# Kernel optimization log

Hardware: AMD Instinct MI355X
Metric: run time of the kernel (lower is better)

## Reference

```python
"""Two layers of a hybrid decoder trunk with parallel head groups (Hymba-style).

Each layer is one conditioned mixer sub-layer with sandwich RMSNorm:
  (shift, scale, gate) = silu(c) @ W_ada + b_ada                       c: (BATCH, D_MODEL)
  h = RMSNorm_pre(x) * (1 + scale) + shift                             x: (BATCH, SEQ, D_MODEL)
  [x_rnn | g_rnn | x_pool | g_pool] = h @ W_in                         single combined input projection
  y_rnn  = RG-LRU(causal depthwise conv4(x_rnn)) * silu(g_rnn)         8 heads x 128
  y_pool = LayerScale(blockdiag(trailing multi-scale mean(x_pool) - x_pool)) * silu(g_pool)
                                                                       4 groups x 256, windows 2/4/8/16
  y = concat(y_rnn, y_pool) @ W_out                                    single output projection
  x = x + gate * RMSNorm_post(y)
All mixing is causal. Output: (BATCH, SEQ, D_MODEL).
"""
import jax
import jax.numpy as jnp
from jax import lax

D_MODEL = 1024
BATCH = 8
SEQ = 4096
DEPTH = 2

D_RNN = D_MODEL
D_POOL = D_MODEL
D_MIX = D_RNN + D_POOL
N_RNN_HEADS = 8
RNN_HEAD_DIM = D_RNN // N_RNN_HEADS
CONV_WIDTH = 4
LRU_C = 8.0
POOL_WINDOWS = (2, 4, 8, 16)
N_POOL_GROUPS = len(POOL_WINDOWS)
POOL_GROUP_DIM = D_POOL // N_POOL_GROUPS
NORM_EPS = 1e-6


def rmsnorm(x, g):
    xf = x.astype(jnp.float32)
    y = xf * lax.rsqrt(jnp.mean(xf * xf, axis=-1, keepdims=True) + NORM_EPS)
    return (y * g.astype(jnp.float32)).astype(x.dtype)


def causal_depthwise_conv(x, w, b):
    y = lax.conv_general_dilated(
        x, w[:, None, :].astype(x.dtype), window_strides=(1,),
        padding=[(CONV_WIDTH - 1, 0)],
        dimension_numbers=("NWC", "WIO", "NWC"),
        feature_group_count=x.shape[-1])
    return y + b


def rg_lru(x, w_a, b_a, w_x, b_x, lam):
    B, S, _ = x.shape
    xh = x.reshape(B, S, N_RNN_HEADS, RNN_HEAD_DIM)
    r = jax.nn.sigmoid(jnp.einsum("bshi,hij->bshj", xh, w_a) + b_a).reshape(B, S, D_RNN)
    i = jax.nn.sigmoid(jnp.einsum("bshi,hij->bshj", xh, w_x) + b_x).reshape(B, S, D_RNN)
    log_a = -LRU_C * r.astype(jnp.float32) * jax.nn.softplus(-lam.astype(jnp.float32))
    a = jnp.exp(log_a)
    mult = jnp.sqrt(-jnp.expm1(2.0 * log_a))
    u = mult * (i * x).astype(jnp.float32)

    def step(h, inp):
        a_t, u_t = inp
        h = a_t * h + u_t
        return h, h

    h0 = jnp.zeros((B, D_RNN), jnp.float32)
    _, hs = lax.scan(step, h0, (jnp.swapaxes(a, 0, 1), jnp.swapaxes(u, 0, 1)))
    return jnp.swapaxes(hs, 0, 1).astype(x.dtype)


def multi_scale_pool(x, w, b, scale):
    B, S, _ = x.shape
    xg = x.reshape(B, S, N_POOL_GROUPS, POOL_GROUP_DIM).astype(jnp.float32)
    cs = jnp.cumsum(xg, axis=1)
    t = jnp.arange(S)
    means = []
    for g, win in enumerate(POOL_WINDOWS):
        csg = cs[:, :, g]
        lagged = jnp.pad(csg, ((0, 0), (win, 0), (0, 0)))[:, :S]
        count = jnp.minimum(t + 1, win).astype(jnp.float32)[None, :, None]
        means.append((csg - lagged) / count)
    pooled = (jnp.stack(means, axis=2) - xg).astype(x.dtype)
    y = jnp.einsum("bsgi,gij->bsgj", pooled, w) + b
    return y.reshape(B, S, D_POOL) * scale


def setup_inputs(seed: int = 0) -> dict:
    key = jax.random.key(seed)
    ks = jax.random.split(key, 24)
    f32 = jnp.float32
    nrm = lambda k, shape, s: jax.random.normal(k, shape, f32) * s
    L = DEPTH
    x = jax.random.normal(ks[0], (BATCH, SEQ, D_MODEL), f32)
    c = jax.random.normal(ks[1], (BATCH, D_MODEL), f32)
    ada_w = nrm(ks[2], (L, D_MODEL, 3 * D_MODEL), 0.5 * D_MODEL ** -0.5)
    ada_b = nrm(ks[3], (L, 3 * D_MODEL), 0.01)
    pre_norm_g = 1.0 + nrm(ks[4], (L, D_MODEL), 0.05)
    w_in = nrm(ks[5], (L, D_MODEL, 2 * D_MIX), D_MODEL ** -0.5)
    conv_w = nrm(ks[6], (L, CONV_WIDTH, D_RNN), CONV_WIDTH ** -0.5)
    conv_b = nrm(ks[7], (L, D_RNN), 0.01)
    gate_a_w = nrm(ks[8], (L, N_RNN_HEADS, RNN_HEAD_DIM, RNN_HEAD_DIM), RNN_HEAD_DIM ** -0.5)
    gate_a_b = nrm(ks[9], (L, N_RNN_HEADS, RNN_HEAD_DIM), 0.01)
    gate_x_w = nrm(ks[10], (L, N_RNN_HEADS, RNN_HEAD_DIM, RNN_HEAD_DIM), RNN_HEAD_DIM ** -0.5)
    gate_x_b = nrm(ks[11], (L, N_RNN_HEADS, RNN_HEAD_DIM), 0.01)
    a_c = jax.random.uniform(ks[12], (L, D_RNN), f32, 0.9, 0.999)
    a0 = a_c ** (1.0 / LRU_C)
    lru_lambda = jnp.log(a0) - jnp.log1p(-a0)
    pool_w = nrm(ks[13], (L, N_POOL_GROUPS, POOL_GROUP_DIM, POOL_GROUP_DIM), POOL_GROUP_DIM ** -0.5)
    pool_b = nrm(ks[14], (L, N_POOL_GROUPS, POOL_GROUP_DIM), 0.01)
    pool_scale = jax.random.uniform(ks[15], (L, D_POOL), f32, 0.5, 1.5)
    w_out = nrm(ks[16], (L, D_MIX, D_MODEL), D_MIX ** -0.5)
    post_norm_g = 1.0 + nrm(ks[17], (L, D_MODEL), 0.05)
    return {"x": x, "c": c, "ada_w": ada_w, "ada_b": ada_b, "pre_norm_g": pre_norm_g,
            "w_in": w_in, "conv_w": conv_w, "conv_b": conv_b,
            "gate_a_w": gate_a_w, "gate_a_b": gate_a_b, "gate_x_w": gate_x_w, "gate_x_b": gate_x_b,
            "lru_lambda": lru_lambda, "pool_w": pool_w, "pool_b": pool_b, "pool_scale": pool_scale,
            "w_out": w_out, "post_norm_g": post_norm_g}


def reference(x, c, ada_w, ada_b, pre_norm_g, w_in, conv_w, conv_b,
              gate_a_w, gate_a_b, gate_x_w, gate_x_b, lru_lambda,
              pool_w, pool_b, pool_scale, w_out, post_norm_g):
    c_act = jax.nn.silu(c)
    for l in range(DEPTH):
        mod = c_act @ ada_w[l] + ada_b[l]
        shift, scale, gate = jnp.split(mod, 3, axis=-1)
        h = rmsnorm(x, pre_norm_g[l]) * (1.0 + scale[:, None, :]) + shift[:, None, :]
        proj = h @ w_in[l]
        x_rnn, g_rnn, x_pool, g_pool = jnp.split(
            proj, [D_RNN, 2 * D_RNN, 2 * D_RNN + D_POOL], axis=-1)
        u = causal_depthwise_conv(x_rnn, conv_w[l], conv_b[l])
        y_rnn = rg_lru(u, gate_a_w[l], gate_a_b[l], gate_x_w[l], gate_x_b[l],
                       lru_lambda[l]) * jax.nn.silu(g_rnn)
        y_pool = multi_scale_pool(x_pool, pool_w[l], pool_b[l], pool_scale[l]) * jax.nn.silu(g_pool)
        y = jnp.concatenate([y_rnn, y_pool], axis=-1) @ w_out[l]
        x = x + gate[:, None, :] * rmsnorm(y, post_norm_g[l])
    return x
```

## Files before the change

kernel.hip:

```cpp
#include <hip/hip_runtime.h>
#include <hip/hip_cooperative_groups.h>
#include <cstdio>
#include <cstdint>
namespace cg = cooperative_groups;
__device__ __forceinline__ int opaque_tid() { int t = threadIdx.x; asm volatile("" : "+v"(t)); return t; }
#if defined(__HIP_DEVICE_COMPILE__)
#pragma clang attribute push (__attribute__((target("no-packed-fp32-ops"))), apply_to = function)
#endif
__device__ __forceinline__ float u2f(unsigned x) { return __builtin_bit_cast(float, x); }
__device__ __forceinline__ float i2f(int x) { return __builtin_bit_cast(float, x); }
__device__ __forceinline__ int f2i(float x) { return __builtin_bit_cast(int, x); }
__device__ __forceinline__ int lane_id_() { return (int)__builtin_amdgcn_mbcnt_hi(~0u, __builtin_amdgcn_mbcnt_lo(~0u, 0u)); }
__device__ __forceinline__ float shfl_xor_(float v, int o) { return i2f(__builtin_amdgcn_ds_bpermute((lane_id_() ^ o) << 2, f2i(v))); }
__device__ __forceinline__ float row_last_(float v) { return i2f(__builtin_amdgcn_ds_bpermute((lane_id_() | 15) << 2, f2i(v))); }
__device__ __forceinline__ void sync_threads_() { __builtin_amdgcn_fence(__ATOMIC_RELEASE, "workgroup"); __builtin_amdgcn_s_barrier(); __builtin_amdgcn_fence(__ATOMIC_ACQUIRE, "workgroup"); }
namespace pg8 {
#define PG8_LAS __attribute__((address_space(3)))
typedef unsigned short bf16_t;
typedef short bf16x8 __attribute__((ext_vector_type(8)));
typedef float f32x4 __attribute__((ext_vector_type(4)));
typedef unsigned u32x4 __attribute__((ext_vector_type(4)));
constexpr int BM = 256, BK = 64, HALF = 128, HTB = HALF * BK * 2  , STAGE_BYTES = 8 * HTB, NXCD = 8, WGM = 8;

__host__ __device__ __forceinline__ int lds_byte(int r, int c) { const int st = (r >> 4) * 2 + (c >> 5), rr = r & 15, cc = c & 31, ob = rr * 64 + cc * 2; return st * 1024 + (ob ^ (((ob >> 9) & 1) << 5)); }
// ... 102 lines not shown
        if (wr == 1) PG8_BAR;
        PG8_WAIT_V(4); PG8_BAR;
        PG8_STAGE(PG8_SB(1, 0), cB + kstep, voffB); PG8_STAGE(PG8_SA(1, 0), cA + kstep, voffA); PG8_STAGE(PG8_SB(1, 1), cB + hstep + kstep, voffB);
        PG8_WAIT_V(6); PG8_BAR;
    }
    for (;;) {
        const bool has_next = S.next(ui + 1, nxt);
        const char* nA = has_next ? (const char*)g.A + (size_t)nxt.pm * tstep : cA; const char* nB = has_next ? (const char*)g.Bt + (size_t)nxt.pn * tstep : cB;
        for (int t = 0; t < nt; t += 2) {
            const bool last = (t == nt - 2);
            const char* a1 = cA + (size_t)(t + 1) * kstep;
            const char* a2 = last ? nA : cA + (size_t)(t + 2) * kstep; const char* b2 = last ? nB : cB + (size_t)(t + 2) * kstep;
            const char* a3 = a2 + kstep; const char* b3 = b2 + kstep;
            if (last && has_next) S.a_ready(nxt);
            if constexpr (SP2) {
            PG8_LDB(B0, 0, 0); PG8_LDB(B1, 0, 1); PG8_SCHED; PG8_LDA(At, 0, 0); PG8_STAGE(PG8_SA(1, 1), a1 + hstep, voffA);
            PG8_WAIT_V(8); PG8_WAIT_L(0); PG8_BAR; PG8_MMA(0, 0, At, B0); PG8_MMA(0, 1, At, B1); PG8_BAR; PG8_SCHED;
            PG8_LDA(At, 0, 1); PG8_STAGE(PG8_SB(0, 0), b2, voffB); PG8_STAGE(PG8_SB(0, 1), b2 + hstep, voffB); PG8_STAGE(PG8_SA(0, 0), a2, voffA);
            PG8_WAIT_V(8); PG8_WAIT_L(0); PG8_BAR; PG8_MMA(1, 0, At, B0); PG8_MMA(1, 1, At, B1); PG8_BAR; PG8_SCHED;
            PG8_LDB(B0, 1, 0); PG8_LDB(B1, 1, 1); PG8_SCHED; PG8_LDA(At, 1, 0); PG8_STAGE(PG8_SA(0, 1), a2 + hstep, voffA);
            PG8_WAIT_V(8); PG8_WAIT_L(0); PG8_BAR; PG8_MMA(0, 0, At, B0); PG8_MMA(0, 1, At, B1); PG8_BAR; PG8_SCHED;
            PG8_LDA(At, 1, 1); PG8_STAGE(PG8_SB(1, 0), b3, voffB); PG8_STAGE(PG8_SB(1, 1), b3 + hstep, voffB); PG8_STAGE(PG8_SA(1, 0), a3, voffA);
            PG8_WAIT_V(8); PG8_WAIT_L(0); PG8_BAR; PG8_MMA(1, 0, At, B0); PG8_MMA(1, 1, At, B1); PG8_BAR; PG8_SCHED;
            } else {
            PG8_LDB(B0, 0, 0); PG8_SCHED; PG8_LDA(At, 0, 0); PG8_STAGE(PG8_SA(1, 1), a1 + hstep, voffA);
            PG8_WAIT_L(8); PG8_BAR; PG8_WAIT_L(0); PG8_MMA(0, 0, At, B0); PG8_BAR; PG8_SCHED;
            PG8_LDB(B1, 0, 1); PG8_STAGE(PG8_SB(0, 0), b2, voffB);
            PG8_BAR; PG8_WAIT_L(0); PG8_MMA(0, 1, At, B1); PG8_BAR;
            PG8_LDA(At, 0, 1); PG8_STAGE(PG8_SA(0, 0), a2, voffA);
            PG8_BAR; PG8_WAIT_L(0); PG8_MMA(1, 0, At, B0); PG8_BAR; PG8_SCHED;
            PG8_STAGE(PG8_SB(0, 1), b2 + hstep, voffB);
            PG8_WAIT_V(6); PG8_BAR; PG8_MMA(1, 1, At, B1); PG8_BAR;
            PG8_LDB(B0, 1, 0); PG8_SCHED; PG8_LDA(At, 1, 0); PG8_STAGE(PG8_SA(0, 1), a2 + hstep, voffA);
            PG8_WAIT_L(8); PG8_BAR; PG8_WAIT_L(0); PG8_MMA(0, 0, At, B0); PG8_BAR; PG8_SCHED;
            PG8_LDB(B1, 1, 1); PG8_STAGE(PG8_SB(1, 0), b3, voffB);
            PG8_BAR; PG8_WAIT_L(0); PG8_MMA(0, 1, At, B1); PG8_BAR;
            PG8_LDA(At, 1, 1); PG8_STAGE(PG8_SA(1, 0), a3, voffA);
            PG8_BAR; PG8_WAIT_L(0); PG8_MMA(1, 0, At, B0); PG8_BAR; PG8_SCHED;
            PG8_STAGE(PG8_SB(1, 1), b3 + hstep, voffB);
            PG8_WAIT_V(6); PG8_BAR; PG8_MMA(1, 1, At, B1); PG8_BAR;
            }
        }
        if constexpr (ALIGN_EPI) { if (wr == 0) PG8_BAR; }
        if constexpr (!Epi::AFTER_DRAIN) { E(acc, cur, wr, wc, fr, fq); S.done(cur); }
        if (!has_next) break;
#pragma unroll
        for (int a = 0; a < 2; ++a)
#pragma unroll
            for (int b = 0; b < 2; ++b)
#pragma unroll
                for (int m = 0; m < 4; ++m)
#pragma unroll
                    for (int n = 0; n < 2; ++n) acc[a][b][m][n] = (f32x4){0.f, 0.f, 0.f, 0.f};
        cur = nxt; cA = nA; cB = nB; ++ui;
        if constexpr (ALIGN_EPI) { if (wr == 1) PG8_BAR; }
    }
    PG8_WAIT_V(0);
    if constexpr (!ALIGN_EPI) { if (wr == 0) PG8_BAR; }
    PG8_BAR;
    if constexpr (Epi::AFTER_DRAIN) { E.fused(acc, cur, wr, wc, fr, fq, lds, wid, lane); S.done(cur); }
#undef PG8_SA
#undef PG8_SB
#undef PG8_STAGE
#undef PG8_LDA
#undef PG8_LDB
#undef PG8_MMA
#undef PG8_WAIT_V
#undef PG8_WAIT_L
#undef PG8_BAR
#undef PG8_SCHED
}
}
#ifndef PG8_SP2
#define PG8_SP2 true
#endif
#ifndef PG8_ALIGN
#define PG8_ALIGN true
#endif
#ifndef MK_N_LAUNCHES
#define MK_N_LAUNCHES 1
#endif

constexpr int NB = 8, SEQ = 4096, D = 1024, T = NB * SEQ, NPROJ = 4096, DMIX = 2048;
constexpr int NPH = 10;
constexpr float EPS = 1e-6f;
constexpr size_t MiB = 1u << 20;
constexpr size_t WS_WIN = 0, WS_WOUT = 16 * MiB, WS_GW = 24 * MiB, WS_PW = 25 * MiB, WS_MOD = 26 * MiB;
constexpr size_t WS_H = 32 * MiB, WS_YCAT = 96 * MiB, WS_PROJ = 224 * MiB, WS_Y = WS_PROJ, WS_U = WS_H, WS_END = 480 * MiB;
constexpr size_t WS_CTL = 28 * MiB, CTL_BYTES = 16384;
constexpr int LDS_BYTES = 147456, LDS_BST_OFF = 131072 + 64;

#define LAS __attribute__((address_space(3)))
typedef unsigned short bf16;
typedef float f32x4 __attribute__((ext_vector_type(4)));
typedef float f32x2 __attribute__((ext_vector_type(2)));
typedef unsigned u32x4 __attribute__((ext_vector_type(4)));
typedef unsigned u32x2 __attribute__((ext_vector_type(2)));
typedef short bf16x8 __attribute__((ext_vector_type(8)));

struct Args { const float* in[18]; float* out; unsigned char* ws; int ph_lo, ph_hi; };

__device__ __forceinline__ unsigned pk2(float lo, float hi) { return pg8::cvt_pk_bf16(lo, hi); }
__device__ __forceinline__ float bflo(unsigned w) { return u2f(w << 16); }
__device__ __forceinline__ float bfhi(unsigned w) { return u2f(w & 0xffff0000u); }
template <int CTRL> __device__ __forceinline__ float dpp_mov_(float v) { return i2f(__builtin_amdgcn_update_dpp(0, f2i(v), CTRL, 0xf, 0xf, true)); }
__device__ __forceinline__ float wave_sum(float v) {
    v += dpp_mov_<0xB1>(v);
    v += dpp_mov_<0x4E>(v);
    v += dpp_mov_<0x141>(v);
    v += dpp_mov_<0x140>(v);
    const float r0 = i2f(__builtin_amdgcn_readlane(f2i(v), 0)), r1 = i2f(__builtin_amdgcn_readlane(f2i(v), 16));
    const float r2 = i2f(__builtin_amdgcn_readlane(f2i(v), 32)), r3 = i2f(__builtin_amdgcn_readlane(f2i(v), 48));
    return (r0 + r1) + (r2 + r3);
}
__device__ __forceinline__ float sigmoidf_(float x) { return 1.0f / (1.0f + __expf(-x)); }
__device__ __forceinline__ float siluf_(float x) { return x / (1.0f + __expf(-x)); }

__device__ __forceinline__ void transpose_tile(const float* W, int K, int N, bf16* WT, LAS float* scr, int k0, int n0, int drow, int lane, float wscale = 1.0f) {
    {
        f32x4 v[8];
#pragma unroll
        for (int i = 0; i < 8; ++i) v[i] = *(const f32x4*)(W + (size_t)(k0 + (lane >> 3) + 8 * i) * N + n0 + (lane & 7) * 4);
#pragma unroll
        for (int i = 0; i < 8; ++i) { LAS float* d = scr + ((lane >> 3) + 8 * i) * 33 + (lane & 7) * 4; d[0] = v[i].x * wscale; d[1] = v[i].y * wscale; d[2] = v[i].z * wscale; d[3] = v[i].w * wscale; }
    }
    asm volatile("s_waitcnt lgkmcnt(0)" ::: "memory");
    const int c = lane & 7;
#pragma unroll
    for (int j = 0; j < 4; ++j) { const int n = (lane >> 3) + 8 * j; const LAS float* s = scr + (8 * c) * 33 + n;
        u32x4 o; o.x = pk2(s[0 * 33], s[1 * 33]); o.y = pk2(s[2 * 33], s[3 * 33]); o.z = pk2(s[4 * 33], s[5 * 33]); o.w = pk2(s[6 * 33], s[7 * 33]);
        *(u32x4*)(WT + (size_t)(drow + n) * K + k0 + 8 * c) = o; }
    asm volatile("s_waitcnt lgkmcnt(0)" ::: "memory");
}
__device__ __forceinline__ void transpose_item(const float* W, int K, int N, bf16* WT, LAS float* scr, int item, int lane) {
    const int nblk = N / 32, kb = item / nblk, nb = item % nblk;
    transpose_tile(W, K, N, WT, scr, 64 * kb, 32 * nb, 32 * nb, lane);
}

__device__ __forceinline__ void phase_prep(const Args& a, LAS unsigned char* lds) {
    const int tid = opaque_tid(), lane = tid & 63, wv = tid >> 6;
    const int G = gridDim.x;
    unsigned char* ws = a.ws;
    {
        LAS float* sc = (LAS float*)lds;
        LAS float* red = (LAS float*)(lds + 32768);
        const float* c = a.in[1]; const float* ada_w = a.in[2]; const float* ada_b = a.in[3];
        float* MOD = (float*)(ws + WS_MOD);
        if ((int)blockIdx.x < 192) {
            for (int i = tid; i < 8192; i += 512) sc[i] = siluf_(c[i]);
            sync_threads_();
            for (int unit = blockIdx.x; unit < 192; unit += G) {
                const int l = unit / 96, cb = (unit % 96) * 32, cl = tid & 31, ks = tid >> 5;
                const float* wp = ada_w + (size_t)l * 1024 * 3072 + (size_t)(ks * 64) * 3072 + cb + cl;
                float acc[8];
#pragma unroll
                for (int b = 0; b < 8; ++b) acc[b] = 0.f;
#pragma unroll 16
                for (int k = 0; k < 64; ++k) { const float w = wp[(size_t)k * 3072];
#pragma unroll
                    for (int b = 0; b < 8; ++b) acc[b] += sc[b * 1024 + ks * 64 + k] * w; }
#pragma unroll
                for (int b = 0; b < 8; ++b) red[(ks * 8 + b) * 32 + cl] = acc[b];
                sync_threads_();
                if (tid < 256) { const int b = tid >> 5; float s = 0.f;
#pragma unroll
                    for (int k2 = 0; k2 < 16; ++k2) s += red[(k2 * 8 + b) * 32 + cl];
// ... 108 lines not shown
        }
    }
}
#define XB_TMO      128
#define XB_XCNT(j)  (256  + 64 * (j))
#define XB_XSUB(j)  (1280 + 64 * (j))
#define XB_XGEN(j)  (2304 + 64 * (j))
#define XB_TOP      3328
#define XB_TOPGEN   3392
#define XCD_BAR_WORDS 3456
#define XB_SPIN_CAP (1u << 18)

__device__ __forceinline__ unsigned xb_ld(unsigned* p)              { return __hip_atomic_load(p, __ATOMIC_RELAXED, __HIP_MEMORY_SCOPE_AGENT); }
__device__ __forceinline__ unsigned xb_add(unsigned* p, unsigned v) { return __hip_atomic_fetch_add(p, v, __ATOMIC_RELAXED, __HIP_MEMORY_SCOPE_AGENT); }
__device__ __forceinline__ unsigned xb_xcc_id() { return (unsigned)__builtin_amdgcn_s_getreg((3 << 11) | 20) & 0xFu; }
#define XB_SPIN(cond, bar) do { unsigned _sp = 0; while (cond) { __builtin_amdgcn_s_sleep(1); \
    if ((++_sp & 255u) == 0u) { if (xb_ld(&(bar)[XB_TMO])) break; if (_sp > XB_SPIN_CAP) { xb_add(&(bar)[XB_TMO], 1u); break; } } } } while (0)

struct XcdBarrier {
    unsigned* bar; unsigned x;
    volatile LAS unsigned* st;
};

__device__ __forceinline__ XcdBarrier xcd_barrier_post(unsigned* bar, volatile LAS unsigned* st) {
    XcdBarrier b; b.bar = bar; b.x = xb_xcc_id(); b.st = st;
    if (threadIdx.x == 0) (void)xb_add(&bar[XB_XCNT(b.x)], 1u);
    return b;
}
__device__ __forceinline__ void xcd_barrier_complete(unsigned* bar, unsigned x, unsigned& nloc, unsigned& nx) {
    const unsigned G = gridDim.x * gridDim.y * gridDim.z;
    unsigned sum, cnt, mine, sp = 0u;
    for (;;) {
        sum = 0u; cnt = 0u; mine = 0u;
#pragma unroll
        for (unsigned j = 0; j < 16; ++j) { const unsigned c = xb_ld(&bar[XB_XCNT(j)]); sum += c; cnt += (c > 0u) ? 1u : 0u; mine = (j == x) ? c : mine; }
        if (sum == G) break;
        __builtin_amdgcn_s_sleep(1);
        if ((++sp & 255u) == 0u) { if (xb_ld(&bar[XB_TMO])) break; if (sp > XB_SPIN_CAP) { xb_add(&bar[XB_TMO], 1u); break; } }
    }
    nloc = mine > 0u ? mine : 1u; nx = cnt > 0u ? cnt : 1u;
}

__device__ __forceinline__ void xcd_barrier(const XcdBarrier& b) {
    asm volatile("s_waitcnt vmcnt(0)" ::: "memory");
    sync_threads_();
    if (threadIdx.x == 0) {
        unsigned* bar = b.bar;
        __builtin_amdgcn_s_waitcnt(0);
        unsigned nloc = b.st[0], nx = b.st[1];
        if (nloc == 0u) { xcd_barrier_complete(bar, b.x, nloc, nx); b.st[0] = nloc; b.st[1] = nx; }
        const unsigned old = xb_add(&bar[XB_XSUB(b.x)], 1u);
        const unsigned gen = old / nloc;
        if (old + 1u == (gen + 1u) * nloc) {
            __builtin_amdgcn_fence(__ATOMIC_RELEASE, "agent");
            asm volatile("s_waitcnt vmcnt(0)" ::: "memory");
            const unsigned og = xb_add(&bar[XB_TOP], 1u);
            const unsigned tg = og / nx;
            if (og + 1u == (tg + 1u) * nx) xb_add(&bar[XB_TOPGEN], 1u);
            else XB_SPIN(xb_ld(&bar[XB_TOPGEN]) == tg, bar);
            __builtin_amdgcn_fence(__ATOMIC_ACQUIRE, "agent");
            xb_add(&bar[XB_XGEN(b.x)], 1u);
            asm volatile("s_waitcnt vmcnt(0)" ::: "memory");
        } else {
            XB_SPIN(xb_ld(&bar[XB_XGEN(b.x)]) == gen, bar);
            __builtin_amdgcn_fence(__ATOMIC_ACQUIRE, "agent");
            asm volatile("s_waitcnt vmcnt(0)" ::: "memory");
        }
    }
    sync_threads_();
}

#define LDS_BARRIER() do { asm volatile("s_waitcnt lgkmcnt(0)" ::: "memory"); __builtin_amdgcn_s_barrier(); asm volatile("" ::: "memory"); } while (0)
constexpr int XROW = 272;
constexpr int CROW = 132;
constexpr int R_XT = 0, R_UT = 35840, R_AT = 70656, R_VT = 87552, R_EP = 104448, R_CWT = 105472, R_GT = 108032, R_YT = 116736;
template <int D> __device__ __forceinline__ float dpp_row_shr(float old, float src) {
    return i2f(__builtin_amdgcn_update_dpp(f2i(old), f2i(src), 0x110 | D, 0xf, 0xf, false)); }
__device__ __forceinline__ float softplus_small_(float e) { return (e < 0.03f) ? e * (1.0f + e * (-0.5f + e * (0.33333334f + e * (-0.25f + e * 0.2f)))) : __builtin_logf(1.0f + e); }
__device__ __forceinline__ float fast_sigmoid(float x) { return __builtin_amdgcn_rcpf(1.0f + __builtin_amdgcn_exp2f(-1.4426950408889634f * x)); }
__device__ __forceinline__ void rnn_unit(const Args& a, int l, int u, LAS unsigned char* lds) {
    const int tid = opaque_tid(), lane = tid & 63, wv = tid >> 6, fr = lane & 15, fq = lane >> 4;
    const int xcd = u & 7, jj = u >> 3, q = jj & 3, bh = (jj >> 2) * 8 + xcd, b = bh >> 3, h = bh & 7;
    const bf16* PROJ = (const bf16*)(a.ws + WS_PROJ); bf16* YCAT = (bf16*)(a.ws + WS_YCAT);
    const bf16* xr_base = PROJ + (size_t)(b * SEQ) * NPROJ + h * 128;
    const bf16* gr_base = PROJ + (size_t)(b * SEQ) * NPROJ + 1024 + h * 128 + q * 32;
    bf16* y_base = YCAT + (size_t)(b * SEQ) * DMIX + h * 128 + q * 32;
    LAS unsigned char* XT = lds + R_XT; LAS unsigned char* UT = lds + R_UT;
    LAS float* AT = (LAS float*)(lds + R_AT); LAS float* VT = (LAS float*)(lds + R_VT);
    LAS unsigned char* GT = lds + R_GT; LAS unsigned char* YT = lds + R_YT;
    const int io_tk = tid >> 2, io_cq = tid & 3;
    const int ck = tid & 15, tg = tid >> 4;
    LAS float* CWT = (LAS float*)(lds + R_CWT);
    for (int i = tid; i < 640; i += 512) { const int r = i >> 7, c = i & 127;
        CWT[i] = (r < 4) ? a.in[6][(size_t)l * 4 * 1024 + r * 1024 + h * 128 + c] : a.in[7][(size_t)l * 1024 + h * 128 + c]; }
    bf16x8 Wf[4][4];
    {
        const bf16* gwp = (const bf16*)(a.ws + WS_GW) + (size_t)((l * 8 + h) * 4 + q) * 64 * 128;
#pragma unroll
        for (int nb = 0; nb < 4; ++nb)
#pragma unroll
            for (int kb = 0; kb < 4; ++kb) Wf[nb][kb] = *(const bf16x8*)(gwp + (nb * 16 + fr) * 128 + kb * 32 + fq * 8);
    }
    LAS float* EP = (LAS float*)(lds + R_EP);
    if (tid < 96) {
        const int r = tid >> 5, c = tid & 31, ch = h * 128 + q * 32 + c; float v;
        if (r == 0) v = -1.4426950408889634f * a.in[9][l * 1024 + ch];
        else if (r == 1) v = -1.4426950408889634f * a.in[11][l * 1024 + ch];
        else v = 8.0f * 1.4426950408889634f * softplus_small_(__builtin_expf(-a.in[12][l * 1024 + ch]));
        EP[r * 32 + c] = v;
    }
    u32x4 pf[4], pfh = (u32x4){0u, 0u, 0u, 0u};
#pragma unroll
    for (int i = 0; i < 4; ++i) { const int id = tid + 512 * i, row = id >> 4, cc = id & 15; pf[i] = *(const u32x4*)(xr_base + (size_t)row * NPROJ + cc * 8); }
    u32x4 gpf = *(const u32x4*)(gr_base + (size_t)io_tk * NPROJ + io_cq * 8);
    const int sc_ci = lane >> 4, sc_sg = lane & 15, sc_c = wv * 4 + sc_ci;
    float hcar = 0.f;
#pragma unroll
    for (int i = 0; i < 4; ++i) { const int id = tid + 512 * i, row = id >> 4, cc = id & 15; *(LAS u32x4*)(XT + (3 + row) * XROW + cc * 16) = pf[i]; }
    if (tid < 48) *(LAS u32x4*)(XT + (tid >> 4) * XROW + (tid & 15) * 16) = pfh;
    for (int tile = 0; tile < SEQ / 128; ++tile) {
        const int t0 = tile * 128;
        LDS_BARRIER();
        {
            const int t0n = (tile + 1 < SEQ / 128) ? t0 + 128 : t0;
#pragma unroll
            for (int i = 0; i < 4; ++i) { const int id = tid + 512 * i, row = id >> 4, cc = id & 15; pf[i] = *(const u32x4*)(xr_base + (size_t)(t0n + row) * NPROJ + cc * 8); }
            if (tid < 48) pfh = *(const u32x4*)(xr_base + (size_t)(t0n - 3 + (tid >> 4)) * NPROJ + (tid & 15) * 8);
        }
        {
            {
                unsigned short yv_[8];
#pragma unroll
                for (int e = 0; e < 8; ++e) yv_[e] = *(const LAS unsigned short*)(YT + (io_cq * 8 + e) * XROW + io_tk * 2);
                u32x4 w; w.x = yv_[0] | ((unsigned)yv_[1] << 16); w.y = yv_[2] | ((unsigned)yv_[3] << 16); w.z = yv_[4] | ((unsigned)yv_[5] << 16); w.w = yv_[6] | ((unsigned)yv_[7] << 16);
                *(u32x4*)(y_base + (size_t)((tile > 0 ? t0 - 128 : 0) + io_tk) * DMIX + io_cq * 8) = w;
            }
            const unsigned gwv[4] = {gpf.x, gpf.y, gpf.z, gpf.w};
#pragma unroll
            for (int e2 = 0; e2 < 4; ++e2) { *(LAS unsigned short*)(GT + (io_cq * 8 + 2 * e2) * XROW + io_tk * 2) = (unsigned short)(gwv[e2] & 0xffffu);
                *(LAS unsigned short*)(GT + (io_cq * 8 + 2 * e2 + 1) * XROW + io_tk * 2) = (unsigned short)(gwv[e2] >> 16); }
            const int t1 = (tile + 1 < SEQ / 128) ? t0 + 128 : t0;
            gpf = *(const u32x4*)(gr_base + (size_t)(t1 + io_tk) * NPROJ + io_cq * 8);
        }
        {
            f32x2 o[4][4], cw[4][4];
            {
                const f32x4 b0 = *(const LAS f32x4*)(CWT + 4 * 128 + ck * 8), b1 = *(const LAS f32x4*)(CWT + 4 * 128 + ck * 8 + 4);
#pragma unroll
                for (int i = 0; i < 4; ++i) { o[i][0] = (f32x2){b0.x, b0.y}; o[i][1] = (f32x2){b0.z, b0.w}; o[i][2] = (f32x2){b1.x, b1.y}; o[i][3] = (f32x2){b1.z, b1.w}; }
            }
#pragma unroll
            for (int k = 0; k < 4; ++k) { const f32x4 w0 = *(const LAS f32x4*)(CWT + k * 128 + ck * 8), w1 = *(const LAS f32x4*)(CWT + k * 128 + ck * 8 + 4);
                cw[k][0] = (f32x2){w0.x, w0.y}; cw[k][1] = (f32x2){w0.z, w0.w}; cw[k][2] = (f32x2){w1.x, w1.y}; cw[k][3] = (f32x2){w1.z, w1.w}; }
#pragma unroll
            for (int r = 0; r < 7; ++r) {
                const u32x4 w = *(const LAS u32x4*)(XT + (tg * 4 + r) * XROW + ck * 16);
                const f32x2 xv[4] = {(f32x2){bflo(w.x), bfhi(w.x)}, (f32x2){bflo(w.y), bfhi(w.y)}, (f32x2){bflo(w.z), bfhi(w.z)}, (f32x2){bflo(w.w), bfhi(w.w)}};
#pragma unroll
                for (int i = 0; i < 4; ++i) { const int k = r - i; if (k >= 0 && k < 4) {
#pragma unroll
                    for (int e = 0; e < 4; ++e) o[i][e] = __builtin_elementwise_fma(cw[k][e], xv[e], o[i][e]); } }
            }
#pragma unroll
            for (int i = 0; i < 4; ++i) { u32x4 w; w.x = pk2(o[i][0].x, o[i][0].y); w.y = pk2(o[i][1].x, o[i][1].y); w.z = pk2(o[i][2].x, o[i][2].y); w.w = pk2(o[i][3].x, o[i][3].y);
                *(LAS u32x4*)(UT + (tg * 4 + i) * XROW + ck * 16) = w; }
        }
        asm volatile("s_waitcnt lgkmcnt(0)" ::: "memory");
        {
            f32x4 acc[4];
#pragma unroll
            for (int nb = 0; nb < 4; ++nb) acc[nb] = (f32x4){0.f, 0.f, 0.f, 0.f};
#pragma unroll
            for (int kb = 0; kb < 4; ++kb) { const bf16x8 uf = *(const LAS bf16x8*)(UT + (wv * 16 + fr) * XROW + kb * 64 + fq * 16);
#pragma unroll
                for (int nb = 0; nb < 4; ++nb) acc[nb] = __builtin_amdgcn_mfma_f32_16x16x32_bf16(Wf[nb][kb], uf, acc[nb], 0, 0, 0); }
            const int tk = wv * 16 + fr;
#pragma unroll
            for (int nb2 = 0; nb2 < 2; ++nb2) {
                const int c0 = nb2 * 16 + 4 * fq;
                const u32x2 uw = *(const LAS u32x2*)(UT + tk * XROW + (q * 32 + c0) * 2);
                const f32x4 uu = (f32x4){bflo(uw.x), bfhi(uw.x), bflo(uw.y), bfhi(uw.y)};
                const f32x4 ra = acc[nb2] + *(const LAS f32x4*)(EP + c0), rx = acc[nb2 + 2] + *(const LAS f32x4*)(EP + 32 + c0), sp8 = *(const LAS f32x4*)(EP + 64 + c0);
#pragma unroll
                for (int e = 0; e < 4; ++e) { const float r = __builtin_amdgcn_rcpf(1.0f + __builtin_amdgcn_exp2f(ra[e])), ig = __builtin_amdgcn_rcpf(1.0f + __builtin_amdgcn_exp2f(rx[e]));
                    const float av = __builtin_amdgcn_exp2f(-r * sp8[e]);
                    const float m2 = __builtin_fmaxf(__builtin_fmaf(-av, av, 1.0f), 0.f);
                    AT[(c0 + e) * CROW + tk] = av; VT[(c0 + e) * CROW + tk] = __builtin_amdgcn_sqrtf(m2) * (ig * uu[e]); }
            }
        }
        LDS_BARRIER();
        {
            const f32x4 a0 = *(const LAS f32x4*)(AT + sc_c * CROW + sc_sg * 8), a1 = *(const LAS f32x4*)(AT + sc_c * CROW + sc_sg * 8 + 4);
            const f32x4 v0 = *(const LAS f32x4*)(VT + sc_c * CROW + sc_sg * 8), v1 = *(const LAS f32x4*)(VT + sc_c * CROW + sc_sg * 8 + 4);
            const float av[8] = {a0.x, a0.y, a0.z, a0.w, a1.x, a1.y, a1.z, a1.w}, vv[8] = {v0.x, v0.y, v0.z, v0.w, v1.x, v1.y, v1.z, v1.w};
            float hl[8], pp[8]; float hcur = 0.f, pcur = 1.f;
#pragma unroll
            for (int j = 0; j < 8; ++j) { hcur = __builtin_fmaf(av[j], hcur, vv[j]); pcur *= av[j]; hl[j] = hcur; pp[j] = pcur; }
            float P = pcur, H = hcur;
            { float Pp = dpp_row_shr<1>(1.f, P), Hp = dpp_row_shr<1>(0.f, H); H = __builtin_fmaf(P, Hp, H); P *= Pp;
              Pp = dpp_row_shr<2>(1.f, P); Hp = dpp_row_shr<2>(0.f, H); H = __builtin_fmaf(P, Hp, H); P *= Pp;
              Pp = dpp_row_shr<4>(1.f, P); Hp = dpp_row_shr<4>(0.f, H); H = __builtin_fmaf(P, Hp, H); P *= Pp;
              Pp = dpp_row_shr<8>(1.f, P); Hp = dpp_row_shr<8>(0.f, H); H = __builtin_fmaf(P, Hp, H); P *= Pp; }
            const float Pe = dpp_row_shr<1>(1.f, P), He = dpp_row_shr<1>(0.f, H);
            const float carry = __builtin_fmaf(Pe, hcar, He);
            const float hend = __builtin_fmaf(P, hcar, H);
            hcar = row_last_(hend);
            const u32x4 gq = *(const LAS u32x4*)(GT + sc_c * XROW + sc_sg * 16);
            const float gvv[8] = {bflo(gq.x), bfhi(gq.x), bflo(gq.y), bfhi(gq.y), bflo(gq.z), bfhi(gq.z), bflo(gq.w), bfhi(gq.w)};
            float yy[8];
#pragma unroll
            for (int j = 0; j < 8; ++j) { const float hv = __builtin_fmaf(pp[j], carry, hl[j]); yy[j] = hv * gvv[j] * fast_sigmoid(gvv[j]); }
            u32x4 yw_; yw_.x = pk2(yy[0], yy[1]); yw_.y = pk2(yy[2], yy[3]); yw_.z = pk2(yy[4], yy[5]); yw_.w = pk2(yy[6], yy[7]);
            *(LAS u32x4*)(YT + sc_c * XROW + sc_sg * 16) = yw_;
        }
#pragma unroll
        for (int i = 0; i < 4; ++i) { const int id = tid + 512 * i, row = id >> 4, cc = id & 15; *(LAS u32x4*)(XT + (3 + row) * XROW + cc * 16) = pf[i]; }
        if (tid < 48) *(LAS u32x4*)(XT + (tid >> 4) * XROW + (tid & 15) * 16) = pfh;
    }
    LDS_BARRIER();
    {
        unsigned short yv_[8];
#pragma unroll
        for (int e = 0; e < 8; ++e) yv_[e] = *(const LAS unsigned short*)(YT + (io_cq * 8 + e) * XROW + io_tk * 2);
        u32x4 w; w.x = yv_[0] | ((unsigned)yv_[1] << 16); w.y = yv_[2] | ((unsigned)yv_[3] << 16); w.z = yv_[4] | ((unsigned)yv_[5] << 16); w.w = yv_[6] | ((unsigned)yv_[7] << 16);
        *(u32x4*)(y_base + (size_t)(SEQ - 128 + io_tk) * DMIX + io_cq * 8) = w;
    }
    LDS_BARRIER();
}

constexpr int PROW = 528;
constexpr int R_XP = 0, R_PT = 42240;
template <int g> __device__ __forceinline__ void pool_units(const Args& a, int l, int u, LAS unsigned char* lds) {
    const int tid = opaque_tid(), lane = tid & 63, wv = tid >> 6, fr = lane & 15, fq = lane >> 4;
    const int bi = u >> 2; constexpr int win = 2 << g;
    const bf16* PROJ = (const bf16*)(a.ws + WS_PROJ); bf16* YCAT = (bf16*)(a.ws + WS_YCAT);
    LAS unsigned char* XP = lds + R_XP; LAS unsigned char* PT = lds + R_PT;
    const bf16* pw = (const bf16*)(a.ws + WS_PW) + (size_t)(l * 4 + g) * 256 * 256;
    bf16x8 Wf[2][8];
#pragma unroll
    for (int nb = 0; nb < 2; ++nb)
#pragma unroll
        for (int kb = 0; kb < 8; ++kb) Wf[nb][kb] = *(const bf16x8*)(pw + (size_t)(wv * 32 + 8 * (fr >> 2) + 4 * nb + (fr & 3)) * 256 + kb * 32 + fq * 8);
    f32x4 pb[2], ps[2];
#pragma unroll
    for (int nb = 0; nb < 2; ++nb) { const int n = wv * 32 + 8 * fq + 4 * nb;
        pb[nb] = *(const f32x4*)(a.in[14] + (size_t)l * 1024 + g * 256 + n); ps[nb] = *(const f32x4*)(a.in[15] + (size_t)l * 1024 + g * 256 + n); }
    const int ck = tid & 31, tg = tid >> 5;
    u32x4 pf[5];
    {
        const int tile = bi * 8, b = tile >> 6, t0 = (tile & 63) * 64;
        const bf16* xp_base = PROJ + (size_t)(b * SEQ) * NPROJ + 2048 + g * 256;
#pragma unroll
        for (int i = 0; i < 5; ++i) { const int id = tid + 512 * i, row = id >> 5, cc = id & 31, t = t0 - 16 + row;
            const u32x4 v = *(const u32x4*)(xp_base + (size_t)(t < 0 ? 0 : t) * NPROJ + cc * 8); pf[i] = (t < 0) ? (u32x4){0u, 0u, 0u, 0u} : v; }
    }
#pragma unroll
    for (int i = 0; i < 5; ++i) { const int id = tid + 512 * i, row = id >> 5, cc = id & 31; *(LAS u32x4*)(XP + row * PROW + cc * 16) = pf[i]; }
    u32x4 gp[4];
    {
        const int tile = bi * 8, b = tile >> 6, t0 = (tile & 63) * 64;
        const bf16* gp_base0 = PROJ + (size_t)(b * SEQ) * NPROJ + 3072 + g * 256;
#pragma unroll
        for (int tb = 0; tb < 4; ++tb)
        { gp[tb] = *(const u32x4*)(gp_base0 + (size_t)(t0 + tb * 16 + fr) * NPROJ + wv * 32 + 8 * fq);
                asm volatile("" : "+v"(gp[tb])); }
    }
    for (int it = 0; it < 8; ++it) {
        const int tile = bi * 8 + it, b = tile >> 6, t0 = (tile & 63) * 64;
        bf16* y_base = YCAT + (size_t)(b * SEQ) * DMIX + 1024 + g * 256;
        LDS_BARRIER();
        {
            const int tile2 = bi * 8 + ((it + 1 < 8) ? it + 1 : it), b2 = tile2 >> 6, t02 = (tile2 & 63) * 64;
            const bf16* xp_base = PROJ + (size_t)(b2 * SEQ) * NPROJ + 2048 + g * 256;
#pragma unroll
            for (int i = 0; i < 5; ++i) { const int id = tid + 512 * i, row = id >> 5, cc = id & 31, t = t02 - 16 + row;
                const u32x4 v = *(const u32x4*)(xp_base + (size_t)(t < 0 ? 0 : t) * NPROJ + cc * 8); pf[i] = (t < 0) ? (u32x4){0u, 0u, 0u, 0u} : v; }
        }
        u32x4 gpn[4];
        {
            const int tile2 = bi * 8 + ((it + 1 < 8) ? it + 1 : it), b2 = tile2 >> 6, t02 = (tile2 & 63) * 64;
            const bf16* gp_base2 = PROJ + (size_t)(b2 * SEQ) * NPROJ + 3072 + g * 256;
#pragma unroll
            for (int tb = 0; tb < 4; ++tb)
                gpn[tb] = *(const u32x4*)(gp_base2 + (size_t)(t02 + tb * 16 + fr) * NPROJ + wv * 32 + 8 * fq);
        }
        {
            float s[8];
#pragma unroll
            for (int e = 0; e < 8; ++e) s[e] = 0.f;
            const int r0 = tg * 4 + 16;
#pragma unroll
            for (int r = r0 - win + 1; r < r0; ++r) { const u32x4 w = *(const LAS u32x4*)(XP + r * PROW + ck * 16);
                s[0] += bflo(w.x); s[1] += bfhi(w.x); s[2] += bflo(w.y); s[3] += bfhi(w.y); s[4] += bflo(w.z); s[5] += bfhi(w.z); s[6] += bflo(w.w); s[7] += bfhi(w.w); }
#pragma unroll
            for (int i = 0; i < 4; ++i) {
                const u32x4 w = *(const LAS u32x4*)(XP + (r0 + i) * PROW + ck * 16);
                const float xv[8] = {bflo(w.x), bfhi(w.x), bflo(w.y), bfhi(w.y), bflo(w.z), bfhi(w.z), bflo(w.w), bfhi(w.w)};
                const int t = t0 + tg * 4 + i; const float inv = __builtin_amdgcn_rcpf((float)((t + 1 < win) ? (t + 1) : win));
                float p[8];
#pragma unroll
                for (int e = 0; e < 8; ++e) { s[e] += xv[e]; p[e] = __builtin_fmaf(s[e], inv, -xv[e]); }
                u32x4 o; o.x = pk2(p[0], p[1]); o.y = pk2(p[2], p[3]); o.z = pk2(p[4], p[5]); o.w = pk2(p[6], p[7]);
                *(LAS u32x4*)(PT + (tg * 4 + i) * PROW + ck * 16) = o;
                const u32x4 wo = *(const LAS u32x4*)(XP + (r0 + i - win + 1) * PROW + ck * 16);
                s[0] -= bflo(wo.x); s[1] -= bfhi(wo.x); s[2] -= bflo(wo.y); s[3] -= bfhi(wo.y); s[4] -= bflo(wo.z); s[5] -= bfhi(wo.z); s[6] -= bflo(wo.w); s[7] -= bfhi(wo.w);
            }
        }
        LDS_BARRIER();
#pragma unroll
        for (int tb = 0; tb < 4; ++tb) {
            f32x4 acc[2] = {(f32x4){0.f, 0.f, 0.f, 0.f}, (f32x4){0.f, 0.f, 0.f, 0.f}};
#pragma unroll
            for (int kb = 0; kb < 8; ++kb) { const bf16x8 pfm = *(const LAS bf16x8*)(PT + (tb * 16 + fr) * PROW + kb * 64 + fq * 16);
#pragma unroll
                for (int nb = 0; nb < 2; ++nb) acc[nb] = __builtin_amdgcn_mfma_f32_16x16x32_bf16(Wf[nb][kb], pfm, acc[nb], 0, 0, 0); }
            const int t = t0 + tb * 16 + fr;
            u32x4 o;
#pragma unroll
            for (int nb = 0; nb < 2; ++nb) {
                const unsigned g0 = nb ? gp[tb].z : gp[tb].x, g1 = nb ? gp[tb].w : gp[tb].y;
                const f32x4 gv = (f32x4){bflo(g0), bfhi(g0), bflo(g1), bfhi(g1)};
                f32x4 r = (acc[nb] + pb[nb]) * ps[nb];
#pragma unroll
                for (int e = 0; e < 4; ++e) r[e] *= gv[e] * fast_sigmoid(gv[e]);
                if (nb == 0) { o.x = pk2(r.x, r.y); o.y = pk2(r.z, r.w); } else { o.z = pk2(r.x, r.y); o.w = pk2(r.z, r.w); } }
            *(u32x4*)(y_base + (size_t)t * DMIX + wv * 32 + 8 * fq) = o;
        }
#pragma unroll
        for (int i = 0; i < 5; ++i) { const int id = tid + 512 * i, row = id >> 5, cc = id & 31; *(LAS u32x4*)(XP + row * PROW + cc * 16) = pf[i]; }
#pragma unroll
        for (int tb = 0; tb < 4; ++tb)
            gp[tb] = gpn[tb];
    }
    LDS_BARRIER();
}

__device__ __forceinline__ void phase_mixer(const Args& a, int l, LAS unsigned char* lds) {
#ifndef MK_MIX
#define MK_MIX 3
#endif
#ifndef MK_DBL_RNN
#define MK_DBL_RNN 0
#endif
#ifndef MK_DBL_POOL
#define MK_DBL_POOL 0
#endif
    for (int rep = 0; rep < 1 + ((l == 0) ? MK_DBL_RNN : 0); ++rep) for (int u = blockIdx.x; u < 256; u += gridDim.x) rnn_unit(a, l, u, lds);
    for (int rep = 0; rep < 1 + ((l == 0) ? MK_DBL_POOL : 0); ++rep) for (int u = blockIdx.x; u < 256; u += gridDim.x) { const int g_ = u & 3; if (g_ == 0) pool_units<0>(a, l, u, lds); else if (g_ == 1) pool_units<1>(a, l, u, lds); else if (g_ == 2) pool_units<2>(a, l, u, lds); else pool_units<3>(a, l, u, lds); }
}
#ifndef MK_DBL_PH
#define MK_DBL_PH -1
#endif
#ifndef MK_MASK
#define MK_MASK 63
#endif
__global__ void __launch_bounds__(512, 2) mk_fwd(Args a) {
    extern __shared__ __attribute__((aligned(16))) unsigned char lds_raw[];
    LAS unsigned char* lds = (LAS unsigned char*)lds_raw;
    cg::grid_group grid = cg::this_grid();
    volatile LAS unsigned* bst = (volatile LAS unsigned*)(lds + LDS_BST_OFF);
    if (threadIdx.x < 4) bst[threadIdx.x] = 0u;
    sync_threads_();
    XcdBarrier xbar = xcd_barrier_post((unsigned*)(a.ws + WS_CTL), bst);
#define GRID_BAR() do { if (a.ph_hi - a.ph_lo > 64) grid.sync(); else xcd_barrier(xbar); } while (0)
    for (int ph = a.ph_lo; ph < a.ph_hi; ++ph) {
#if MK_DBL_PH >= 0
      for (int rep = 0; rep < ((ph == MK_DBL_PH) ? 2 : 1); ++rep) {
        if (rep) GRID_BAR();
#endif
        if (ph == 0) { if (MK_MASK & 1) phase_prep(a, lds); }
        else if (ph == 1) { if (MK_MASK & 2) phase_h0(a); }
        else {
            const int l = (ph - 2) >> 2, sub = (ph - 2) & 3;
            if (sub == 0) { if (MK_MASK & 4) {
                pg8::Gemm g{(const pg8::bf16_t*)(a.ws + WS_H), (const pg8::bf16_t*)(a.ws + WS_WIN) + (size_t)l * NPROJ * D, T, NPROJ, D};
                pg8::StaticOrder S; S.init(T, NPROJ, gridDim.x, (int)blockIdx.x);
                pg8::EpiBf16<0> E{(pg8::bf16_t*)(a.ws + WS_PROJ), NPROJ, nullptr, 0, 0, 1.f};
                pg8::gemm_phase<pg8::EpiBf16<0>, pg8::StaticOrder, PG8_ALIGN, PG8_SP2>(lds, g, S, E); }
            } else if (sub == 1) {
                if (MK_MASK & 8) phase_mixer(a, l, lds);
            } else if (sub == 2) { if (MK_MASK & 16) {
                pg8::Gemm g{(const pg8::bf16_t*)(a.ws + WS_YCAT), (const pg8::bf16_t*)(a.ws + WS_WOUT) + (size_t)l * D * DMIX, T, D, DMIX};
                pg8::StaticOrder S; S.init(T, D, gridDim.x, (int)blockIdx.x);
                pg8::EpiBf16<0> E{(pg8::bf16_t*)(a.ws + WS_Y), D, nullptr, 0, 0, 1.f};
                pg8::gemm_phase<pg8::EpiBf16<0>, pg8::StaticOrder, PG8_ALIGN, PG8_SP2>(lds, g, S, E); }
            } else {
                if (MK_MASK & 32) { if (l == 0) phase_post<0>(a); else phase_post<1>(a); }
            }
        }
#if MK_DBL_PH >= 0
      }
#endif
        if (ph + 1 < a.ph_hi) GRID_BAR();
    }
}

#if defined(__HIP_DEVICE_COMPILE__)
#pragma clang attribute pop
#endif

extern "C" void kernel_launch(void* const* d_in, const int* in_sizes, int n_in, void* d_out, int out_size, void* d_ws, size_t ws_size, hipStream_t stream) {
    static int grid = 0;
    if (grid == 0) {
        if (n_in != 18 || in_sizes[0] != T * D || out_size != T * D || ws_size < WS_END) {
            fprintf(stderr, "kernel_launch: unexpected shapes (n_in %d, in0 %d, out %d, ws %zu); nothing launched\n", n_in, n_in > 0 ? in_sizes[0] : -1, out_size, ws_size); grid = -1; return; }
        int dev = 0, cus = 0, per_cu = 0;
        if (hipGetDevice(&dev) != hipSuccess || hipDeviceGetAttribute(&cus, hipDeviceAttributeMultiprocessorCount, dev) != hipSuccess) { grid = -1; return; }
        if (hipFuncSetAttribute((const void*)mk_fwd, hipFuncAttributeMaxDynamicSharedMemorySize, LDS_BYTES) != hipSuccess) { fprintf(stderr, "kernel_launch: hipFuncSetAttribute failed\n"); grid = -1; return; }
        if (hipOccupancyMaxActiveBlocksPerMultiprocessor(&per_cu, (const void*)mk_fwd, 512, LDS_BYTES) != hipSuccess || per_cu < 1) { fprintf(stderr, "kernel_launch: occupancy query says %d blocks per CU\n", per_cu); per_cu = 1; }
        (void)hipGetLastError();
        grid = cus;
    }
    if (grid < 0) return;
    Args a{};
    for (int i = 0; i < 18; ++i) a.in[i] = (const float*)d_in[i];
    a.out = (float*)d_out; a.ws = (unsigned char*)d_ws;
    if (hipMemsetAsync((char*)d_ws + WS_CTL, 0, CTL_BYTES, stream) != hipSuccess) { fprintf(stderr, "kernel_launch: memset of the barrier words failed\n"); return; }
#if MK_N_LAUNCHES == 1
    a.ph_lo = 0; a.ph_hi = NPH;
    void* args[] = {&a};
    const hipError_t e = hipLaunchCooperativeKernel((const void*)mk_fwd, dim3(grid), dim3(512), args, LDS_BYTES, stream);
    if (e != hipSuccess) fprintf(stderr, "kernel_launch: cooperative launch failed: %s (grid %d)\n", hipGetErrorString(e), grid);
#else
    for (int ph = 0; ph < NPH; ++ph) {
        a.ph_lo = ph; a.ph_hi = ph + 1;
        hipLaunchKernelGGL(mk_fwd, dim3(grid), dim3(512), LDS_BYTES, stream, a);
    }
#endif
}
```

Before: 1.232 ms.

## Split projection output into four contiguous segments and reuse pool halo from LDS

The input-projection GEMM epilogue now writes its output as four separate column segments, each with row stride 1024, instead of one interleaved 4096-wide row. The RNN and pool mixer units read from these compact segments, so their strided row loads touch fewer distinct memory pages. The pool unit no longer reloads the 16-row causal halo from global memory for each tile; it copies the tail rows of the previous tile already held in LDS. The RG-LRU a and v values are also interleaved in LDS so they are written and read with paired and quad vector accesses. The change relies on the epilogue correctly handling the new segment parameters, which are not visible here.

```diff
diff --git a/kernel.hip b/kernel.hip
--- a/kernel.hip
+++ b/kernel.hip
@@ -208,6 +208,7 @@
 #endif
 
 constexpr int NB = 8, SEQ = 4096, D = 1024, T = NB * SEQ, NPROJ = 4096, DMIX = 2048;
+constexpr int PSTR = 1024; constexpr size_t PSEG = (size_t)T * 1024;
 constexpr int NPH = 10;
 constexpr float EPS = 1e-6f;
 constexpr size_t MiB = 1u << 20;
@@ -482,8 +483,8 @@
     const int tid = opaque_tid(), lane = tid & 63, wv = tid >> 6, fr = lane & 15, fq = lane >> 4;
     const int xcd = u & 7, jj = u >> 3, q = jj & 3, bh = (jj >> 2) * 8 + xcd, b = bh >> 3, h = bh & 7;
     const bf16* PROJ = (const bf16*)(a.ws + WS_PROJ); bf16* YCAT = (bf16*)(a.ws + WS_YCAT);
-    const bf16* xr_base = PROJ + (size_t)(b * SEQ) * NPROJ + h * 128;
-    const bf16* gr_base = PROJ + (size_t)(b * SEQ) * NPROJ + 1024 + h * 128 + q * 32;
+    const bf16* xr_base = PROJ + 0 * PSEG + (size_t)(b * SEQ) * PSTR + h * 128;
+    const bf16* gr_base = PROJ + 1 * PSEG + (size_t)(b * SEQ) * PSTR + h * 128 + q * 32;
     bf16* y_base = YCAT + (size_t)(b * SEQ) * DMIX + h * 128 + q * 32;
     LAS unsigned char* XT = lds + R_XT; LAS unsigned char* UT = lds + R_UT;
     LAS float* AT = (LAS float*)(lds + R_AT); LAS float* VT = (LAS float*)(lds + R_VT);
@@ -511,8 +512,8 @@
     }
     u32x4 pf[4], pfh = (u32x4){0u, 0u, 0u, 0u};
 #pragma unroll
-    for (int i = 0; i < 4; ++i) { const int id = tid + 512 * i, row = id >> 4, cc = id & 15; pf[i] = *(const u32x4*)(xr_base + (size_t)row * NPROJ + cc * 8); }
-    u32x4 gpf = *(const u32x4*)(gr_base + (size_t)io_tk * NPROJ + io_cq * 8);
+    for (int i = 0; i < 4; ++i) { const int id = tid + 512 * i, row = id >> 4, cc = id & 15; pf[i] = *(const u32x4*)(xr_base + (size_t)row * PSTR + cc * 8); }
+    u32x4 gpf = *(const u32x4*)(gr_base + (size_t)io_tk * PSTR + io_cq * 8);
     const int sc_ci = lane >> 4, sc_sg = lane & 15, sc_c = wv * 4 + sc_ci;
     float hcar = 0.f;
 #pragma unroll
@@ -524,8 +525,8 @@
         {
             const int t0n = (tile + 1 < SEQ / 128) ? t0 + 128 : t0;
 #pragma unroll
-            for (int i = 0; i < 4; ++i) { const int id = tid + 512 * i, row = id >> 4, cc = id & 15; pf[i] = *(const u32x4*)(xr_base + (size_t)(t0n + row) * NPROJ + cc * 8); }
-            if (tid < 48) pfh = *(const u32x4*)(xr_base + (size_t)(t0n - 3 + (tid >> 4)) * NPROJ + (tid & 15) * 8);
+            for (int i = 0; i < 4; ++i) { const int id = tid + 512 * i, row = id >> 4, cc = id & 15; pf[i] = *(const u32x4*)(xr_base + (size_t)(t0n + row) * PSTR + cc * 8); }
+            if (tid < 48) pfh = *(const u32x4*)(xr_base + (size_t)(t0n - 3 + (tid >> 4)) * PSTR + (tid & 15) * 8);
         }
         {
             {
@@ -540,7 +541,7 @@
             for (int e2 = 0; e2 < 4; ++e2) { *(LAS unsigned short*)(GT + (io_cq * 8 + 2 * e2) * XROW + io_tk * 2) = (unsigned short)(gwv[e2] & 0xffffu);
                 *(LAS unsigned short*)(GT + (io_cq * 8 + 2 * e2 + 1) * XROW + io_tk * 2) = (unsigned short)(gwv[e2] >> 16); }
             const int t1 = (tile + 1 < SEQ / 128) ? t0 + 128 : t0;
-            gpf = *(const u32x4*)(gr_base + (size_t)(t1 + io_tk) * NPROJ + io_cq * 8);
+            gpf = *(const u32x4*)(gr_base + (size_t)(t1 + io_tk) * PSTR + io_cq * 8);
         }
         {
             f32x2 o[4][4], cw[4][4];
@@ -585,14 +586,14 @@
                 for (int e = 0; e < 4; ++e) { const float r = __builtin_amdgcn_rcpf(1.0f + __builtin_amdgcn_exp2f(ra[e])), ig = __builtin_amdgcn_rcpf(1.0f + __builtin_amdgcn_exp2f(rx[e]));
                     const float av = __builtin_amdgcn_exp2f(-r * sp8[e]);
                     const float m2 = __builtin_fmaxf(__builtin_fmaf(-av, av, 1.0f), 0.f);
-                    AT[(c0 + e) * CROW + tk] = av; VT[(c0 + e) * CROW + tk] = __builtin_amdgcn_sqrtf(m2) * (ig * uu[e]); }
+                    *(LAS f32x2*)(AT + ((c0 + e) * CROW + tk) * 2) = (f32x2){av, __builtin_amdgcn_sqrtf(m2) * (ig * uu[e])}; }
             }
         }
         LDS_BARRIER();
         {
-            const f32x4 a0 = *(const LAS f32x4*)(AT + sc_c * CROW + sc_sg * 8), a1 = *(const LAS f32x4*)(AT + sc_c * CROW + sc_sg * 8 + 4);
-            const f32x4 v0 = *(const LAS f32x4*)(VT + sc_c * CROW + sc_sg * 8), v1 = *(const LAS f32x4*)(VT + sc_c * CROW + sc_sg * 8 + 4);
-            const float av[8] = {a0.x, a0.y, a0.z, a0.w, a1.x, a1.y, a1.z, a1.w}, vv[8] = {v0.x, v0.y, v0.z, v0.w, v1.x, v1.y, v1.z, v1.w};
+            const LAS f32x4* avp = (const LAS f32x4*)(AT + (sc_c * CROW + sc_sg * 8) * 2);
+            const f32x4 q0 = avp[0], q1 = avp[1], q2 = avp[2], q3 = avp[3];
+            const float av[8] = {q0.x, q0.z, q1.x, q1.z, q2.x, q2.z, q3.x, q3.z}, vv[8] = {q0.y, q0.w, q1.y, q1.w, q2.y, q2.w, q3.y, q3.w};
             float hl[8], pp[8]; float hcur = 0.f, pcur = 1.f;
 #pragma unroll
             for (int j = 0; j < 8; ++j) { hcur = __builtin_fmaf(av[j], hcur, vv[j]); pcur *= av[j]; hl[j] = hcur; pp[j] = pcur; }
@@ -646,23 +647,26 @@
     for (int nb = 0; nb < 2; ++nb) { const int n = wv * 32 + 8 * fq + 4 * nb;
         pb[nb] = *(const f32x4*)(a.in[14] + (size_t)l * 1024 + g * 256 + n); ps[nb] = *(const f32x4*)(a.in[15] + (size_t)l * 1024 + g * 256 + n); }
     const int ck = tid & 31, tg = tid >> 5;
-    u32x4 pf[5];
+    u32x4 pf[4], hal;
+    const int hr = tid >> 5, hc = tid & 31;
     {
         const int tile = bi * 8, b = tile >> 6, t0 = (tile & 63) * 64;
-        const bf16* xp_base = PROJ + (size_t)(b * SEQ) * NPROJ + 2048 + g * 256;
-#pragma unroll
-        for (int i = 0; i < 5; ++i) { const int id = tid + 512 * i, row = id >> 5, cc = id & 31, t = t0 - 16 + row;
-            const u32x4 v = *(const u32x4*)(xp_base + (size_t)(t < 0 ? 0 : t) * NPROJ + cc * 8); pf[i] = (t < 0) ? (u32x4){0u, 0u, 0u, 0u} : v; }
-    }
-#pragma unroll
-    for (int i = 0; i < 5; ++i) { const int id = tid + 512 * i, row = id >> 5, cc = id & 31; *(LAS u32x4*)(XP + row * PROW + cc * 16) = pf[i]; }
+        const bf16* xp_base = PROJ + 2 * PSEG + (size_t)(b * SEQ) * PSTR + g * 256;
+#pragma unroll
+        for (int i = 0; i < 4; ++i) { const int id = tid + 512 * i, row = id >> 5, cc = id & 31; pf[i] = *(const u32x4*)(xp_base + (size_t)(t0 + row) * PSTR + cc * 8); }
+        const int th = t0 - 16 + hr;
+        const u32x4 hv = *(const u32x4*)(xp_base + (size_t)(th < 0 ? 0 : th) * PSTR + hc * 8); hal = (th < 0) ? (u32x4){0u, 0u, 0u, 0u} : hv;
+    }
+#pragma unroll
+    for (int i = 0; i < 4; ++i) { const int id = tid + 512 * i, row = id >> 5, cc = id & 31; *(LAS u32x4*)(XP + (16 + row) * PROW + cc * 16) = pf[i]; }
+    *(LAS u32x4*)(XP + hr * PROW + hc * 16) = hal;
     u32x4 gp[4];
     {
         const int tile = bi * 8, b = tile >> 6, t0 = (tile & 63) * 64;
-        const bf16* gp_base0 = PROJ + (size_t)(b * SEQ) * NPROJ + 3072 + g * 256;
+        const bf16* gp_base0 = PROJ + 3 * PSEG + (size_t)(b * SEQ) * PSTR + g * 256;
 #pragma unroll
         for (int tb = 0; tb < 4; ++tb)
-        { gp[tb] = *(const u32x4*)(gp_base0 + (size_t)(t0 + tb * 16 + fr) * NPROJ + wv * 32 + 8 * fq);
+        { gp[tb] = *(const u32x4*)(gp_base0 + (size_t)(t0 + tb * 16 + fr) * PSTR + wv * 32 + 8 * fq);
                 asm volatile("" : "+v"(gp[tb])); }
     }
     for (int it = 0; it < 8; ++it) {
@@ -671,18 +675,18 @@
         LDS_BARRIER();
         {
             const int tile2 = bi * 8 + ((it + 1 < 8) ? it + 1 : it), b2 = tile2 >> 6, t02 = (tile2 & 63) * 64;
-            const bf16* xp_base = PROJ + (size_t)(b2 * SEQ) * NPROJ + 2048 + g * 256;
-#pragma unroll
-            for (int i = 0; i < 5; ++i) { const int id = tid + 512 * i, row = id >> 5, cc = id & 31, t = t02 - 16 + row;
-                const u32x4 v = *(const u32x4*)(xp_base + (size_t)(t < 0 ? 0 : t) * NPROJ + cc * 8); pf[i] = (t < 0) ? (u32x4){0u, 0u, 0u, 0u} : v; }
-        }
+            const bf16* xp_base = PROJ + 2 * PSEG + (size_t)(b2 * SEQ) * PSTR + g * 256;
+#pragma unroll
+            for (int i = 0; i < 4; ++i) { const int id = tid + 512 * i, row = id >> 5, cc = id & 31; pf[i] = *(const u32x4*)(xp_base + (size_t)(t02 + row) * PSTR + cc * 8); }
+        }
+        hal = *(const LAS u32x4*)(XP + (64 + hr) * PROW + hc * 16);
         u32x4 gpn[4];
         {
             const int tile2 = bi * 8 + ((it + 1 < 8) ? it + 1 : it), b2 = tile2 >> 6, t02 = (tile2 & 63) * 64;
-            const bf16* gp_base2 = PROJ + (size_t)(b2 * SEQ) * NPROJ + 3072 + g * 256;
+            const bf16* gp_base2 = PROJ + 3 * PSEG + (size_t)(b2 * SEQ) * PSTR + g * 256;
 #pragma unroll
             for (int tb = 0; tb < 4; ++tb)
-                gpn[tb] = *(const u32x4*)(gp_base2 + (size_t)(t02 + tb * 16 + fr) * NPROJ + wv * 32 + 8 * fq);
+                gpn[tb] = *(const u32x4*)(gp_base2 + (size_t)(t02 + tb * 16 + fr) * PSTR + wv * 32 + 8 * fq);
         }
         {
             float s[8];
@@ -727,7 +731,8 @@
             *(u32x4*)(y_base + (size_t)t * DMIX + wv * 32 + 8 * fq) = o;
         }
 #pragma unroll
-        for (int i = 0; i < 5; ++i) { const int id = tid + 512 * i, row = id >> 5, cc = id & 31; *(LAS u32x4*)(XP + row * PROW + cc * 16) = pf[i]; }
+        for (int i = 0; i < 4; ++i) { const int id = tid + 512 * i, row = id >> 5, cc = id & 31; *(LAS u32x4*)(XP + (16 + row) * PROW + cc * 16) = pf[i]; }
+        *(LAS u32x4*)(XP + hr * PROW + hc * 16) = hal;
 #pragma unroll
         for (int tb = 0; tb < 4; ++tb)
             gp[tb] = gpn[tb];
@@ -775,7 +780,7 @@
             if (sub == 0) { if (MK_MASK & 4) {
                 pg8::Gemm g{(const pg8::bf16_t*)(a.ws + WS_H), (const pg8::bf16_t*)(a.ws + WS_WIN) + (size_t)l * NPROJ * D, T, NPROJ, D};
                 pg8::StaticOrder S; S.init(T, NPROJ, gridDim.x, (int)blockIdx.x);
-                pg8::EpiBf16<0> E{(pg8::bf16_t*)(a.ws + WS_PROJ), NPROJ, nullptr, 0, 0, 1.f};
+                pg8::EpiBf16<0> E{(pg8::bf16_t*)(a.ws + WS_PROJ), PSTR, nullptr, 1024, PSEG, 1.f};
                 pg8::gemm_phase<pg8::EpiBf16<0>, pg8::StaticOrder, PG8_ALIGN, PG8_SP2>(lds, g, S, E); }
             } else if (sub == 1) {
                 if (MK_MASK & 8) phase_mixer(a, l, lds);
```

Measured after the change: 1.218 ms. No clear change (-1.1%).
